# Kernel tuning notes

Hardware: AMD Instinct MI355X
Metric: run time of the kernel (lower is better)

The kernel has to match this reference:

```python
import jax, jax.numpy as jnp
from jax import lax

D_MODEL = 1024
BATCH = 8
SEQ = 4096
DEPTH = 4

GRID_W = 64
CTX_LEN = 256
HEAD_DIM = 64
A_HEADS = 6
A_W = A_HEADS * HEAD_DIM
W_LORA = 64
A_LORA = 64
G_LORA = 128
A_COLS = 3 * A_W + W_LORA + A_LORA + G_LORA
B_GROUPS = 4
B_W = B_GROUPS * HEAD_DIM
CHUNK = 128
B_COLS = 2 * B_W
C_HEADS = 6
C_KV_HEADS = 2
C_GROUP = C_HEADS // C_KV_HEADS
C_W = C_HEADS * HEAD_DIM
C_KV_W = C_KV_HEADS * HEAD_DIM
C_COLS = C_W + 2 * C_KV_W
Q_BLOCK = 128
ROPE_THETA = 10000.0
ROPE_PAIRS = HEAD_DIM // 4
MIX_W = A_W + B_W + C_W
IN_COLS = A_COLS + B_COLS + C_COLS
D_FF = -(-8 * D_MODEL // (3 * 256)) * 256
NORM_EPS = 1e-6
GN_EPS = 64e-5


def rmsnorm(x, g):
    xf = x.astype(jnp.float32)
    y = xf * lax.rsqrt(jnp.mean(xf * xf, axis=-1, keepdims=True) + NORM_EPS)
    return (y * g.astype(jnp.float32)).astype(x.dtype)


def modulate(h, shift, scale):
    return h * (1 + scale) + shift


def swiglu(h, w1, w2):
    gate, up = jnp.split(h @ w1, 2, axis=-1)
    return (jax.nn.silu(gate) * up) @ w2


def short_conv3(z, w):
    zp = jnp.pad(z, ((0, 0), (1, 1), (0, 0)))
    return zp[:, :-2] * w[0] + zp[:, 1:-1] * w[1] + zp[:, 2:] * w[2]


def rope1d(x, ang):
    half = x.shape[-1] // 2
    cos = jnp.cos(ang).astype(x.dtype)
    sin = jnp.sin(ang).astype(x.dtype)
    x1, x2 = x[..., :half], x[..., half:]
    return jnp.concatenate([x1 * cos - x2 * sin, x2 * cos + x1 * sin], axis=-1)


def rope2d(x, ang_row, ang_col):
    half = HEAD_DIM // 2
    return jnp.concatenate([rope1d(x[..., :half], ang_row[None, :, None, :]),
                            rope1d(x[..., half:], ang_col[None, :, None, :])], axis=-1)


def heads(t):
    return t.reshape(t.shape[:-1] + (t.shape[-1] // HEAD_DIM, HEAD_DIM))


def rwkv_prepare(zA, conv, w0, w_up, a0, a_up, g_up, k_k, k_a):
    zA = short_conv3(zA, conv)
    r, k, v, wd, ad, gd = jnp.split(
        zA, [A_W, 2 * A_W, 3 * A_W, 3 * A_W + W_LORA, 3 * A_W + W_LORA + A_LORA], axis=-1)
    w_pre = (w0[:, None, None, :] + jnp.einsum('btr,drc->dbtc', jnp.tanh(wd), w_up)).astype(jnp.float32)
    decay = jnp.exp(-jnp.exp(-jax.nn.softplus(-w_pre) - 0.5))
    a = jax.nn.sigmoid(a0[:, None, None, :] + jnp.einsum('btr,drc->dbtc', ad, a_up))
    g = jax.nn.sigmoid(gd) @ g_up
    kk = heads(k * k_k).astype(jnp.float32)
    kk = kk / jnp.maximum(jnp.sqrt(jnp.sum(kk * kk, axis=-1, keepdims=True)), 1e-12)
    k_dir = k[None] * (1 + (a - 1) * k_a)
    return heads(r), heads(decay), heads(k_dir), heads(v), kk, heads(a), g


def _two_dirs(fwd, bwd):
    return jnp.moveaxis(jnp.stack([fwd, jnp.flip(bwd, axis=1)]).astype(jnp.float32), 2, 0)


def rwkv_scan(r, decay, k_dir, v, kk, a, state0):
    def step(S, inp):
        r_t, w_t, k_t, v_t, kk_t, a_t = inp
        sa = jnp.einsum('dbhij,dbhj->dbhi', S, -kk_t)
        S = S * w_t[..., None, :] + sa[..., :, None] * (kk_t * a_t)[..., None, :] + v_t[..., :, None] * k_t[..., None, :]
        return S, jnp.einsum('dbhij,dbhj->dbhi', S, r_t)
    xs = (_two_dirs(r, r), _two_dirs(decay[0], decay[1]), _two_dirs(k_dir[0], k_dir[1]),
          _two_dirs(v, v), _two_dirs(kk, kk), _two_dirs(a[0], a[1]))
    S, y = lax.scan(step, state0, xs)
    y = jnp.moveaxis(y, 0, 2)
    return y[0] + jnp.flip(y[1], axis=1), S


def rwkv_output(y_sum, r, k_dir, v, g, r_k, ln_g, ln_b, dtype):
    mu = jnp.mean(y_sum, axis=-1, keepdims=True)
    var = jnp.mean(jnp.square(y_sum - mu), axis=-1, keepdims=True)
    yn = ((y_sum - mu) * lax.rsqrt(var + GN_EPS)).reshape(y_sum.shape[:2] + (A_W,))
    yn = yn * ln_g.astype(jnp.float32) + ln_b.astype(jnp.float32)
    bonus = jnp.sum((r[None] * k_dir * r_k).astype(jnp.float32), axis=(0, -1))[..., None] * v.astype(jnp.float32)
    out = (yn + bonus.reshape(yn.shape)) * g.astype(jnp.float32)
    return out.astype(dtype)


def spatial_gate(zB, norm_g, sg_w, sg_b):
    zB = jax.nn.gelu(zB)
    u, v = jnp.split(zB, 2, axis=-1)
    n_b, t = v.shape[:2]
    v = rmsnorm(v.reshape(n_b, t, B_GROUPS, HEAD_DIM), norm_g.reshape(B_GROUPS, HEAD_DIM))
    v = v.reshape(n_b, t // CHUNK, CHUNK, B_GROUPS, HEAD_DIM)
    mixed = jnp.einsum('gpq,bnqgc->bnpgc', sg_w, v) + sg_b.T[:, :, None]
    return u * mixed.reshape(n_b, t, B_W)


def _split_qkv(zC):
    q, k, v = jnp.split(zC, [C_W, C_W + C_KV_W], axis=-1)
    return heads(q), heads(k), heads(v)


def _attend(q, keys, vals):
    s = jnp.einsum('bqhgd,bkhd->bhgqk', q, keys).astype(jnp.float32) * (HEAD_DIM ** -0.5)
    p = jax.nn.softmax(s, axis=-1).astype(vals.dtype)
    return jnp.einsum('bhgqk,bkhd->bqhgd', p, vals)


def gqa_attention(zC, zCc, q_g, k_g, ang_row, ang_col, need_ctx_out):
    q, k, v = _split_qkv(zC)
    qc, kc, vc = _split_qkv(zCc)
    q = rope2d(rmsnorm(q, q_g), ang_row, ang_col)
    k = rope2d(rmsnorm(k, k_g), ang_row, ang_col)
    kc = rmsnorm(kc, k_g)
    k_all = jnp.concatenate([k, kc], axis=1)
    v_all = jnp.concatenate([v, vc], axis=1)
    n_b, t = q.shape[:2]
    qb = q.reshape(n_b, t // Q_BLOCK, Q_BLOCK, C_KV_HEADS, C_GROUP, HEAD_DIM).swapaxes(0, 1)
    o = lax.map(lambda qblk: _attend(qblk, k_all, v_all), qb)
    o = o.swapaxes(0, 1).reshape(n_b, t, C_W)
    oc = None
    if need_ctx_out:
        qc = rmsnorm(qc, q_g).reshape(qc.shape[:2] + (C_KV_HEADS, C_GROUP, HEAD_DIM))
        oc = _attend(qc, kc, vc).reshape(qc.shape[:2] + (C_W,))
    return o, oc


def hybrid_layer(x, xc, c_act, cc_act, ang_row, ang_col, need_ctx_out,
                 n1, n2, ada_w, ada_b, w_in, conv, w0, w_up, a0, a_up, g_up, k_k, k_a, r_k,
                 ln_g, ln_b, sg_norm, sg_w, sg_b, q_g, k_g, w_out, w1, w2):
    sh1, sc1, g1, sh2, sc2, g2 = jnp.split((c_act @ ada_w + ada_b)[:, None, :], 6, axis=-1)
    shc1, scc1, gc1, shc2, scc2, gc2 = jnp.split(cc_act @ ada_w + ada_b, 6, axis=-1)
    z = modulate(rmsnorm(x, n1), sh1, sc1) @ w_in
    zc = modulate(rmsnorm(xc, n1), shc1, scc1) @ w_in
    zA, zB, zC = jnp.split(z, [A_COLS, A_COLS + B_COLS], axis=-1)
    zAc, zBc, zCc = jnp.split(zc, [A_COLS, A_COLS + B_COLS], axis=-1)

    pa = (conv, w0, w_up, a0, a_up, g_up, k_k, k_a)
    rc, dc, kdc, vcc, kkc, ac, gcA = rwkv_prepare(zAc, *pa)
    state0 = jnp.zeros((2, x.shape[0], A_HEADS, HEAD_DIM, HEAD_DIM), jnp.float32)
    yc, state_ctx = rwkv_scan(rc, dc, kdc, vcc, kkc, ac, state0)
    r, d, kd, v, kk, a, gA = rwkv_prepare(zA, *pa)
    y, _ = rwkv_scan(r, d, kd, v, kk, a, state_ctx)
    oA = rwkv_output(y, r, kd, v, gA, r_k, ln_g, ln_b, x.dtype)
    oB = spatial_gate(zB, sg_norm, sg_w, sg_b)
    oC, oCc = gqa_attention(zC, zCc, q_g, k_g, ang_row, ang_col, need_ctx_out)

    x = x + g1 * (jnp.concatenate([oA, oB, oC], axis=-1) @ w_out)
    x = x + g2 * swiglu(modulate(rmsnorm(x, n2), sh2, sc2), w1, w2)
    if need_ctx_out:
        oAc = rwkv_output(yc, rc, kdc, vcc, gcA, r_k, ln_g, ln_b, xc.dtype)
        oBc = spatial_gate(zBc, sg_norm, sg_w, sg_b)
        xc = xc + gc1 * (jnp.concatenate([oAc, oBc, oCc], axis=-1) @ w_out)
        xc = xc + gc2 * swiglu(modulate(rmsnorm(xc, n2), shc2, scc2), w1, w2)
    return x, xc


def setup_inputs(seed: int = 0) -> dict:
    key = jax.random.key(seed)
    ks = jax.random.split(key, 32)
    f32 = jnp.float32

    def nrm(k, shape, scale):
        return jax.random.normal(k, shape, f32) * scale

    conv_base = jnp.array([0.25, 0.8, 0.25], f32)[None, :, None]
    return {
        "x": nrm(ks[0], (BATCH, SEQ, D_MODEL), 1.0),
        "c": nrm(ks[1], (BATCH, D_MODEL), 1.0),
        "ctx": nrm(ks[2], (BATCH, CTX_LEN, D_MODEL), 1.0),
        "c_ctx": nrm(ks[3], (D_MODEL,), 1.0),
        "norm1_g": 1.0 + nrm(ks[4], (DEPTH, D_MODEL), 0.05),
        "norm2_g": 1.0 + nrm(ks[5], (DEPTH, D_MODEL), 0.05),
        "ada_w": nrm(ks[6], (DEPTH, D_MODEL, 6 * D_MODEL), 0.5 * D_MODEL ** -0.5),
        "ada_b": nrm(ks[7], (DEPTH, 6 * D_MODEL), 0.02),
        "w_in": nrm(ks[8], (DEPTH, D_MODEL, IN_COLS), D_MODEL ** -0.5),
        "rwkv_conv": conv_base + nrm(ks[9], (DEPTH, 3, A_COLS), 0.05),
        "rwkv_w0": jax.random.uniform(ks[10], (DEPTH, 2, A_W), f32, -5.0, 0.5),
        "rwkv_w_up": nrm(ks[11], (DEPTH, 2, W_LORA, A_W), 0.5 * W_LORA ** -0.5),
        "rwkv_a0": nrm(ks[12], (DEPTH, 2, A_W), 0.5),
        "rwkv_a_up": nrm(ks[13], (DEPTH, 2, A_LORA, A_W), 0.5 * A_LORA ** -0.5),
        "rwkv_g_up": nrm(ks[14], (DEPTH, G_LORA, A_W), G_LORA ** -0.5),
        "rwkv_k_k": 0.85 + nrm(ks[15], (DEPTH, A_W), 0.05),
        "rwkv_k_a": 1.0 + nrm(ks[16], (DEPTH, A_W), 0.05),
        "rwkv_r_k": nrm(ks[17], (DEPTH, A_HEADS, HEAD_DIM), 0.1),
        "rwkv_ln_g": 1.0 + nrm(ks[18], (DEPTH, A_W), 0.05),
        "rwkv_ln_b": nrm(ks[19], (DEPTH, A_W), 0.02),
        "sg_norm_g": 1.0 + nrm(ks[20], (DEPTH, B_W), 0.05),
        "sg_w": nrm(ks[21], (DEPTH, B_GROUPS, CHUNK, CHUNK), CHUNK ** -0.5),
        "sg_b": 1.0 + nrm(ks[22], (DEPTH, B_GROUPS, CHUNK), 0.05),
        "q_norm_g": 1.0 + nrm(ks[23], (DEPTH, HEAD_DIM), 0.05),
        "k_norm_g": 1.0 + nrm(ks[24], (DEPTH, HEAD_DIM), 0.05),
        "w_out": nrm(ks[25], (DEPTH, MIX_W, D_MODEL), MIX_W ** -0.5),
        "ffn_w1": nrm(ks[26], (DEPTH, D_MODEL, 2 * D_FF), D_MODEL ** -0.5),
        "ffn_w2": nrm(ks[27], (DEPTH, D_FF, D_MODEL), D_FF ** -0.5),
        "final_norm_g": 1.0 + nrm(ks[28], (D_MODEL,), 0.05),
    }


def reference(x, c, ctx, c_ctx, norm1_g, norm2_g, ada_w, ada_b, w_in, rwkv_conv, rwkv_w0, rwkv_w_up,
              rwkv_a0, rwkv_a_up, rwkv_g_up, rwkv_k_k, rwkv_k_a, rwkv_r_k, rwkv_ln_g, rwkv_ln_b,
              sg_norm_g, sg_w, sg_b, q_norm_g, k_norm_g, w_out, ffn_w1, ffn_w2, final_norm_g):
    n_tok = x.shape[1]
    ROWS = n_tok // GRID_W
    row = jnp.repeat(jnp.arange(ROWS, dtype=jnp.float32), GRID_W)
    col = jnp.tile(jnp.arange(GRID_W, dtype=jnp.float32), ROWS)
    inv_freq = ROPE_THETA ** (-jnp.arange(ROPE_PAIRS, dtype=jnp.float32) / ROPE_PAIRS)
    ang_row = row[:, None] * inv_freq[None, :]
    ang_col = col[:, None] * inv_freq[None, :]
    c_act = jax.nn.silu(c)
    cc_act = jax.nn.silu(c_ctx)
# ... rest of the reference not shown
```

## Files before the change

### kernel.hip

```cpp
#include <hip/hip_runtime.h>
#include <hip/hip_bf16.h>
#include <hip/hip_cooperative_groups.h>
#include <cstdio>
namespace cg = cooperative_groups;

typedef __attribute__((ext_vector_type(8))) short bf16x8;
typedef __attribute__((ext_vector_type(4))) float f32x4;
typedef unsigned short u16;
typedef __attribute__((ext_vector_type(2))) float float2v;

#define DEV __device__ __forceinline__
DEV int tid_l() { int t = threadIdx.x; asm volatile("" : "+v"(t)); return t; }
DEV int bid_l() { int b = blockIdx.x; asm volatile("" : "+s"(b)); return b; }

constexpr int DM = 1024, NBATCH = 8, SEQ = 4096, DEPTH = 4, CTXL = 256;
constexpr int MC = NBATCH * CTXL;
constexpr int ML = NBATCH * SEQ;
constexpr int MT = MC + ML;
constexpr int INC = 2560, DFF = 2816;
constexpr int NMT = MT / 128;
#ifndef PROBE_MASK
#define PROBE_MASK 0
#endif
#define SCAN_REP 1
#define ATT_REP 1
#define SG_REP 1

struct P {
  const float *x, *c, *ctx, *c_ctx, *n1g, *n2g, *ada_w, *ada_b, *w_in, *conv, *w0, *w_up, *a0, *a_up, *g_up,
      *k_k, *k_a, *r_k, *ln_g, *ln_b, *sgn, *sg_w, *sg_b, *q_g, *k_g, *w_out, *w1, *w2, *fng;
  float* out;
  u16 *wIn, *wOut, *w1t, *w2t, *wUpT, *aUpT, *gUpT, *sgW;
  float *mods, *rope;
  int* cnt;
  float* xc;
  u16 *act, *z, *h, *vTl, *vTc;
  float *y, *bonus, *invn;
  float *rss1, *rss2, *bz, *bh;
  u16* act2;
};

typedef __attribute__((ext_vector_type(2))) __bf16 bf16x2v;
typedef __attribute__((ext_vector_type(2))) float f32x2v;
DEV unsigned pk2(float a, float b) {
  f32x2v v = {a, b};
  bf16x2v r = __builtin_convertvector(v, bf16x2v);
  return *(unsigned*)&r;
}
DEV u16 f2bf(float f) { return (u16)(pk2(f, 0.f) & 0xffffu); }
DEV float bf2f(u16 h) { return __uint_as_float(((unsigned)h) << 16); }
DEV float sigmoidf_(float x) { return __builtin_amdgcn_rcpf(1.f + __expf(-x)); }
DEV float siluf_(float x) { return x * __builtin_amdgcn_rcpf(1.f + __expf(-x)); }
DEV float geluf_(float x) {
  float u = 0.7978845608028654f * (x + 0.044715f * x * x * x);
  return 0.5f * x * (1.f + tanhf(u));
}
DEV int swz(int r, int ch) { return r * 128 + ((ch ^ ((r >> 1) & 7)) << 4); }

template <int CTRL>
DEV float dppf(float v) {
  return __int_as_float(__builtin_amdgcn_update_dpp(0, __float_as_int(v), CTRL, 0xF, 0xF, false));
}
DEV float red16_sum(float v) {
  v += dppf<0xB1>(v);
  v += dppf<0x4E>(v);
  v += dppf<0x141>(v);
  v += dppf<0x140>(v);
  return v;
}
DEV float red16_max(float v) {
  v = fmaxf(v, dppf<0xB1>(v));
  v = fmaxf(v, dppf<0x4E>(v));
  v = fmaxf(v, dppf<0x141>(v));
  v = fmaxf(v, dppf<0x140>(v));
  return v;
}
DEV float wave_sum(float v) {
#pragma unroll
  for (int o = 32; o >= 1; o >>= 1) v += __shfl_xor(v, o);
  return v;
}
DEV f32x4 mfma16(bf16x8 a, bf16x8 b, f32x4 c) { return __builtin_amdgcn_mfma_f32_16x16x32_bf16(a, b, c, 0, 0, 0); }


DEV void gbar(unsigned* cnt, unsigned& epoch) {
  asm volatile("s_waitcnt vmcnt(0) lgkmcnt(0)" ::: "memory");
  __syncthreads();
  epoch += gridDim.x;
  if (threadIdx.x == 0) {
    __builtin_amdgcn_fence(__ATOMIC_RELEASE, "agent");
    asm volatile("s_waitcnt vmcnt(0)" ::: "memory");
    __hip_atomic_fetch_add(cnt, 1u, __ATOMIC_RELAXED, __HIP_MEMORY_SCOPE_AGENT);
    unsigned sp = 0;
    while (__hip_atomic_load(cnt, __ATOMIC_RELAXED, __HIP_MEMORY_SCOPE_AGENT) < epoch) {
      __builtin_amdgcn_s_sleep(1);
      if (++sp > (1u << 22)) break;
    }
    __builtin_amdgcn_fence(__ATOMIC_ACQUIRE, "agent");
    asm volatile("s_waitcnt vmcnt(0)" ::: "memory");
  }
  __syncthreads();
}

DEV void tr_tile(const float* __restrict__ src, u16* __restrict__ dst, int K, int N, int kt, int nt, bool il, float* lds) {
  const int tid = tid_l();
  const int k0 = kt * 64, n0 = nt * 64;
  {
    const int c = tid & 63, r0 = tid >> 6;
#pragma unroll
    for (int i = 0; i < 16; ++i) {
      int r = r0 + i * 4;
      lds[r * 65 + c] = src[(size_t)(k0 + r) * N + n0 + c];
    }
  }
  __syncthreads();
  {
    const int ch = tid & 7, nn0 = tid >> 3;
#pragma unroll
    for (int i = 0; i < 2; ++i) {
      const int n = nn0 + i * 32;
      const int gn = n0 + n;
      int np = gn;
      if (il) {
        int j = gn < DFF ? gn : gn - DFF;
        np = (j >> 4) * 32 + (j & 15) + (gn < DFF ? 0 : 16);
      }
      const float* sp = lds + (ch * 8) * 65 + n;
      uint4 o;
      o.x = pk2(sp[0 * 65], sp[1 * 65]);
      o.y = pk2(sp[2 * 65], sp[3 * 65]);
      o.z = pk2(sp[4 * 65], sp[5 * 65]);
      o.w = pk2(sp[6 * 65], sp[7 * 65]);
      *(uint4*)(dst + (size_t)np * K + k0 + ch * 8) = o;
    }
  }
  __syncthreads();
}

DEV void phase0(const P& p, char* smem) {
  float* lds = (float*)smem;
  const int tid = tid_l();
  constexpr int C0 = 2560, C1 = C0 + 1024, C2 = C1 + 5632, C3 = C2 + 2816, C4 = C3 + 48, C5 = C4 + 48, C6 = C5 + 48,
                C7 = C6 + 64, C8 = C7 + 384, C9 = C8 + 1;
  for (int it = bid_l(); it < C9; it += gridDim.x) {
    if (it < C6) {
      const float* src; u16* dst; int K, N, kt, nt; bool il = false;
      if (it < C0) {
        int l = it / 640, r = it % 640;
        src = p.w_in + (size_t)l * 1024 * 2560; dst = p.wIn + (size_t)l * 2560 * 1024; K = 1024; N = 2560; kt = r / 40; nt = r % 40;
      } else if (it < C1) {
        int i2 = it - C0, l = i2 / 256, r = i2 % 256;
        src = p.w_out + (size_t)l * 1024 * 1024; dst = p.wOut + (size_t)l * 1024 * 1024; K = 1024; N = 1024; kt = r / 16; nt = r % 16;
      } else if (it < C2) {
        int i2 = it - C1, l = i2 / 1408, r = i2 % 1408;
        src = p.w1 + (size_t)l * 1024 * 5632; dst = p.w1t + (size_t)l * 5632 * 1024; K = 1024; N = 5632; kt = r / 88; nt = r % 88; il = true;
      } else if (it < C3) {
        int i2 = it - C2, l = i2 / 704, r = i2 % 704;
        src = p.w2 + (size_t)l * 2816 * 1024; dst = p.w2t + (size_t)l * 1024 * 2816; K = 2816; N = 1024; kt = r / 16; nt = r % 16;
      } else if (it < C4) {
        int i2 = it - C3, bb = i2 / 6;
        src = p.w_up + (size_t)bb * 64 * 384; dst = p.wUpT + (size_t)bb * 384 * 64; K = 64; N = 384; kt = 0; nt = i2 % 6;
      } else if (it < C5) {
        int i2 = it - C4, bb = i2 / 6;
        src = p.a_up + (size_t)bb * 64 * 384; dst = p.aUpT + (size_t)bb * 384 * 64; K = 64; N = 384; kt = 0; nt = i2 % 6;
      } else {
        int i2 = it - C5, l = i2 / 12, r = i2 % 12;
        src = p.g_up + (size_t)l * 128 * 384; dst = p.gUpT + (size_t)l * 384 * 128; K = 128; N = 384; kt = r / 6; nt = r % 6;
      }
      tr_tile(src, dst, K, N, kt, nt, il, lds);
    } else if (it < C7) {
      int i2 = it - C6;
      for (int i = 0; i < 16; ++i) {
        int e = i2 * 4096 + i * 256 + tid;
        p.sgW[e] = f2bf(p.sg_w[e]);
      }
    } else if (it < C8) {
      int i2 = it - C7, l = i2 / 96, cb = i2 % 96;
      for (int e = tid; e < 9 * 1024; e += 256) {
        int s = e >> 10, k = e & 1023;
        float v = s < 8 ? p.c[s * 1024 + k] : p.c_ctx[k];
        lds[e] = siluf_(v);
      }
      __syncthreads();
      const int col = tid & 63, kq = tid >> 6;
      const int n = cb * 64 + col;
      float acc[9];
#pragma unroll
      for (int s = 0; s < 9; ++s) acc[s] = 0.f;
      const float* wp = p.ada_w + (size_t)l * 1024 * 6144 + n;
#pragma unroll 4
      for (int k = kq * 256; k < kq * 256 + 256; ++k) {
        float w = wp[(size_t)k * 6144];
#pragma unroll
        for (int s = 0; s < 9; ++s) acc[s] += lds[s * 1024 + k] * w;
      }
      __syncthreads();
      float* red = lds + 9216;
#pragma unroll
      for (int s = 0; s < 9; ++s) red[(kq * 9 + s) * 64 + col] = acc[s];
      __syncthreads();
      for (int e = tid; e < 9 * 64; e += 256) {
        int s = e >> 6, cc = e & 63;
        float v = red[(0 * 9 + s) * 64 + cc] + red[(1 * 9 + s) * 64 + cc] + red[(2 * 9 + s) * 64 + cc] + red[(3 * 9 + s) * 64 + cc];
        int nn = cb * 64 + cc;
        p.mods[((size_t)l * 9 + s) * 6144 + nn] = v + p.ada_b[l * 6144 + nn];
      }
      __syncthreads();
    } else {
      for (int e = tid; e < 1024; e += 256) {
        int pos = e >> 4, i = e & 15;
        float inv = powf(10000.f, -(float)i / 16.f);
        float ang = (float)pos * inv;
        p.rope[e * 2] = cosf(ang);
        p.rope[e * 2 + 1] = sinf(ang);
      }
      if (tid < 64) p.cnt[tid] = 0;
    }
  }
}

DEV void norm_phase(const P& p, int l, const float* __restrict__ g, int shoff, int scoff, int row_lo, bool from_input) {
  const int tid = tid_l();
  const int lane = tid & 63;
  const int gw = bid_l() * 4 + (tid >> 6), nw = gridDim.x * 4;
  const float* lat = from_input ? p.x : p.out;
  const float* cx = from_input ? p.ctx : p.xc;
  for (int r0 = row_lo + gw; r0 < MT; r0 += 4 * nw) {
    float4 v[4][4];
#pragma unroll
    for (int u = 0; u < 4; ++u) {
      const int r = r0 + u * nw;
      if (r < MT) {
        const float* src = r < MC ? cx + (size_t)r * DM : lat + (size_t)(r - MC) * DM;
#pragma unroll
        for (int i = 0; i < 4; ++i) v[u][i] = *(const float4*)(src + i * 256 + lane * 4);
      }
    }
#pragma unroll
    for (int u = 0; u < 4; ++u) {
      const int r = r0 + u * nw;
      if (r < MT) {
        const int s = r < MC ? 8 : (r - MC) >> 12;
        const float* md = p.mods + ((size_t)l * 9 + s) * 6144;
        float ss = 0.f;
#pragma unroll
        for (int i = 0; i < 4; ++i) ss += v[u][i].x * v[u][i].x + v[u][i].y * v[u][i].y + v[u][i].z * v[u][i].z + v[u][i].w * v[u][i].w;
        ss = wave_sum(ss);
        const float rstd = rsqrtf(ss * (1.f / DM) + 1e-6f);
#pragma unroll
        for (int i = 0; i < 4; ++i) {
          const int c = i * 256 + lane * 4;
          float4 gg = *(const float4*)(g + c);
          float4 sh = *(const float4*)(md + shoff + c);
          float4 sc = *(const float4*)(md + scoff + c);
          float o0 = v[u][i].x * rstd * gg.x * (1.f + sc.x) + sh.x;
          float o1 = v[u][i].y * rstd * gg.y * (1.f + sc.y) + sh.y;
          float o2 = v[u][i].z * rstd * gg.z * (1.f + sc.z) + sh.z;
          float o3 = v[u][i].w * rstd * gg.w * (1.f + sc.w) + sh.w;
          uint2 o;
          o.x = pk2(o0, o1);
          o.y = pk2(o2, o3);
          *(uint2*)(p.act + (size_t)r * DM + c) = o;
        }
      }
    }
  }
}

DEV void final_norm(const P& p) {
  const int tid = tid_l();
  const int lane = tid & 63;
  const int gw = bid_l() * 4 + (tid >> 6), nw = gridDim.x * 4;
  for (int r0 = gw; r0 < ML; r0 += 4 * nw) {
    float4 v[4][4];
#pragma unroll
    for (int u = 0; u < 4; ++u) {
      const int r = r0 + u * nw;
      if (r < ML) {
#pragma unroll
        for (int i = 0; i < 4; ++i) v[u][i] = *(const float4*)(p.out + (size_t)r * DM + i * 256 + lane * 4);
      }
    }
#pragma unroll
    for (int u = 0; u < 4; ++u) {
      const int r = r0 + u * nw;
      if (r < ML) {
        const float rstd = rsqrtf(p.rss1[MC + r] * (1.f / DM) + 1e-6f);
#pragma unroll
        for (int i = 0; i < 4; ++i) {
          const int c = i * 256 + lane * 4;
          float4 gg = *(const float4*)(p.fng + c);
          float4 o;
          o.x = v[u][i].x * rstd * gg.x;
          o.y = v[u][i].y * rstd * gg.y;
          o.z = v[u][i].z * rstd * gg.z;
          o.w = v[u][i].w * rstd * gg.w;
          *(float4*)(p.out + (size_t)r * DM + c) = o;
        }
      }
// ... 243 lines not shown
              yv[ni][1] = acc[mi][ni][1] * rstd * gv[ni].y;
              yv[ni][2] = acc[mi][ni][2] * rstd * gv[ni].z;
              yv[ni][3] = acc[mi][ni][3] * rstd * gv[ni].w;
            }
            if (r >= MC) {
              const int tt = (r - MC) & 4095;
              const int prow = tt >> 6, pcol = tt & 63;
              const float* rr_ = p.rope + (prow * 16 + quad * 4) * 2;
              const float* rc_ = p.rope + (pcol * 16 + quad * 4) * 2;
              const float4 ra = *(const float4*)rr_, rb = *(const float4*)(rr_ + 4);
              const float4 ca = *(const float4*)rc_, cb = *(const float4*)(rc_ + 4);
              const float cr[4] = {ra.x, ra.z, rb.x, rb.z}, sr[4] = {ra.y, ra.w, rb.y, rb.w};
              const float cc[4] = {ca.x, ca.z, cb.x, cb.z}, sc[4] = {ca.y, ca.w, cb.y, cb.w};
#pragma unroll
              for (int j = 0; j < 4; ++j) {
                const float a0 = yv[0][j] * cr[j] - yv[1][j] * sr[j], a1 = yv[1][j] * cr[j] + yv[0][j] * sr[j];
                const float a2 = yv[2][j] * cc[j] - yv[3][j] * sc[j], a3 = yv[3][j] * cc[j] + yv[2][j] * sc[j];
                yv[0][j] = a0; yv[1][j] = a1; yv[2][j] = a2; yv[3][j] = a3;
              }
            }
#pragma unroll
            for (int ni = 0; ni < 4; ++ni)
              *(uint2*)(p.z + (size_t)r * INC + cw0 + ni * 16 + quad * 4) =
                  make_uint2(pk2(yv[ni][0] * qs, yv[ni][1] * qs), pk2(yv[ni][2] * qs, yv[ni][3] * qs));
            __builtin_amdgcn_sched_barrier(0);
          }
        } else {
          const int kvh = hh - 8;
#pragma unroll
          for (int mi = 0; mi < 4; ++mi) {
            const int r = em0 + wr * 64 + mi * 16 + l15;
            u16* vb;
            int vstride;
            if (r < MC) { vb = p.vTc + ((size_t)(((r >> 8) * 2 + kvh) * 64)) * CTXL + (r & 255); vstride = CTXL; }
            else { const int rr = r - MC; vb = p.vTl + ((size_t)(((rr >> 12) * 2 + kvh) * 64)) * SEQ + (rr & 4095); vstride = SEQ; }
#pragma unroll
            for (int ni = 0; ni < 4; ++ni)
#pragma unroll
              for (int j = 0; j < 4; ++j) vb[(size_t)(ni * 16 + quad * 4 + j) * vstride] = f2bf(acc[mi][ni][j]);
            __builtin_amdgcn_sched_barrier(0);
          }
        }
      }
    } else if constexpr (EPI == EPI_RES) {
      const int s = em0 < MC ? 8 : (em0 - MC) >> 12;
      const float* gate = p.mods + ((size_t)l * 9 + s) * 6144 + goff;
      float4 gv[4], gm[4];
#pragma unroll
      for (int ni = 0; ni < 4; ++ni) {
        gv[ni] = *(const float4*)(gate + cw0 + ni * 16 + quad * 4);
        gm[ni] = make_float4(0.f, 0.f, 0.f, 0.f);
        if (gx.aout) {
          const float4 g4 = *(const float4*)(gx.gnext + cw0 + ni * 16 + quad * 4);
          const float4 s4 = *(const float4*)(p.mods + ((size_t)gx.lmod * 9 + s) * 6144 + gx.scoff + cw0 + ni * 16 + quad * 4);
          gm[ni] = make_float4(g4.x * (1.f + s4.x), g4.y * (1.f + s4.y), g4.z * (1.f + s4.z), g4.w * (1.f + s4.w));
        }
      }
#pragma unroll
      for (int mi = 0; mi < 4; ++mi) {
        const int r = em0 + wr * 64 + mi * 16 + l15;
        const float* src;
        if (l == 0 && goff == 2048) src = r < MC ? p.ctx + (size_t)r * DM : p.x + (size_t)(r - MC) * DM;
        else src = r < MC ? p.xc + (size_t)r * DM : p.out + (size_t)(r - MC) * DM;
        float* dst = r < MC ? p.xc + (size_t)r * DM : p.out + (size_t)(r - MC) * DM;
        float ssq = 0.f;
#pragma unroll
        for (int ni = 0; ni < 4; ++ni) {
          const int c = cw0 + ni * 16 + quad * 4;
          const float4 xv = *(const float4*)(src + c);
          float4 o;
          o.x = xv.x + gv[ni].x * acc[mi][ni][0];
          o.y = xv.y + gv[ni].y * acc[mi][ni][1];
          o.z = xv.z + gv[ni].z * acc[mi][ni][2];
          o.w = xv.w + gv[ni].w * acc[mi][ni][3];
          *(float4*)(dst + c) = o;
          ssq += o.x * o.x + o.y * o.y + o.z * o.z + o.w * o.w;
          if (gx.aout) {
            *(uint2*)(gx.aout + (size_t)r * DM + c) =
                make_uint2(pk2(o.x * gm[ni].x, o.y * gm[ni].y), pk2(o.z * gm[ni].z, o.w * gm[ni].w));
          }
        }
        ssq += __shfl_xor(ssq, 16);
        ssq += __shfl_xor(ssq, 32);
        if (quad == 0) unsafeAtomicAdd(gx.rss_acc + r, ssq);
        __builtin_amdgcn_sched_barrier(0);
      }
    } else {
      const int hc0 = (en0 >> 1) + wc * 32;
#pragma unroll
      for (int mi = 0; mi < 4; ++mi) {
        const int r = em0 + wr * 64 + mi * 16 + l15;
#pragma unroll
        for (int pp = 0; pp < 2; ++pp) {
          float hv[4];
#pragma unroll
          for (int j = 0; j < 4; ++j) hv[j] = siluf_(acc[mi][2 * pp][j]) * acc[mi][2 * pp + 1][j];
          *(uint2*)(p.h + (size_t)r * DFF + hc0 + pp * 16 + quad * 4) = make_uint2(pk2(hv[0], hv[1]), pk2(hv[2], hv[3]));
        }
        __builtin_amdgcn_sched_barrier(0);
      }
    }
  }
}
#undef G_GL
#undef G_LS
#undef G_COMPUTE
#undef G_MAP

template <int LPR>
DEV float red_lpr(float v) {
  v += dppf<0xB1>(v);
  v += dppf<0x4E>(v);
  if (LPR >= 8) v += dppf<0x141>(v);
  if (LPR >= 16) v += dppf<0x140>(v);
  return v;
}

constexpr int SCAN_LPR = 8;
constexpr int SCAN_RPB = 256 / SCAN_LPR;
constexpr int SCAN_NPART = 64 / SCAN_RPB;
constexpr int SCAN_JL = 64 / SCAN_LPR;
constexpr int SCAN_ITEMS = 96 * SCAN_NPART;

DEV float red8_sum(float v) {
  v += dppf<0xB1>(v);
  v += dppf<0x4E>(v);
  v += dppf<0x141>(v);
  return v;
}
DEV float tanh_fast(float x) {
  float e = __expf(2.f * x);
  return 1.f - 2.f * __builtin_amdgcn_rcpf(1.f + e);
}

struct ChunkPos { int len, rowbase, tlo; };
DEV ChunkPos chunk_pos(int c, int d, int b) {
  ChunkPos cp;
  const int s0 = c * 16;
  int pos0;
  if (s0 < 256) { cp.len = 256; pos0 = s0; cp.rowbase = b * 256; }
  else { cp.len = 4096; pos0 = s0 - 256; cp.rowbase = MC + b * 4096; }
  cp.tlo = d ? (cp.len - 16 - pos0) : pos0;
  return cp;
}

constexpr int SC_R = 0, SC_KD = 12288, SC_V = 24576, SC_W = 30720, SC_KA = 38912, SC_NKK = 47104;

DEV void cvt8(const uint4 u, float4& lo, float4& hi) {
  lo.x = __uint_as_float(u.x << 16); lo.y = __uint_as_float(u.x & 0xffff0000u);
  lo.z = __uint_as_float(u.y << 16); lo.w = __uint_as_float(u.y & 0xffff0000u);
  hi.x = __uint_as_float(u.z << 16); hi.y = __uint_as_float(u.z & 0xffff0000u);
  hi.z = __uint_as_float(u.w << 16); hi.w = __uint_as_float(u.w & 0xffff0000u);
}

DEV void scan_item(const P& p, int l, int item, char* smem) {
  const int tid = tid_l(), lane = tid & 63, wid = tid >> 6, l15 = lane & 15, quad = lane >> 4;
  constexpr int LPR = SCAN_LPR, RPB = SCAN_RPB, JL = SCAN_JL, NV = RPB / 8;
  const int scan = item / SCAN_NPART, part = item % SCAN_NPART;
  const int d = scan / 48, b = (scan % 48) / 6, h = scan % 6;
  const int rloc = tid / LPR, jq = tid % LPR;
  const int irow = part * RPB + rloc;
  const int j0 = jq * JL;

  const int c_ts = (tid & 127) >> 3, c_ch = tid & 7;
  const int c_col = (tid < 128 ? 0 : 384) + h * 64 + c_ch * 8;
  const int v_ts = tid / NV, v_ch = tid % NV;
  const int v_col = 768 + h * 64 + part * RPB + v_ch * 8;
// ... 451 lines not shown
    const int hh = it % 6;
    const int m0 = mt * 128;
    bf16x8 a[2][4];
#pragma unroll
    for (int mi = 0; mi < 2; ++mi)
#pragma unroll
      for (int ks = 0; ks < 4; ++ks)
        a[mi][ks] = *(const bf16x8*)(p.z + (size_t)(m0 + wid * 32 + mi * 16 + l15) * INC + 1280 + ks * 32 + quad * 8);
    {
      f32x4 acc[2][4];
#pragma unroll
      for (int mi = 0; mi < 2; ++mi)
#pragma unroll
        for (int ni = 0; ni < 4; ++ni) acc[mi][ni] = f32x4{0.f, 0.f, 0.f, 0.f};
#pragma unroll
      for (int ks = 0; ks < 4; ++ks) {
        bf16x8 bb[4];
#pragma unroll
        for (int ni = 0; ni < 4; ++ni)
          bb[ni] = *(const bf16x8*)(p.gUpT + ((size_t)l * 384 + hh * 64 + ni * 16 + l15) * 128 + ks * 32 + quad * 8);
#pragma unroll
        for (int mi = 0; mi < 2; ++mi)
#pragma unroll
          for (int ni = 0; ni < 4; ++ni) acc[mi][ni] = mfma16(bb[ni], a[mi][ks], acc[mi][ni]);
      }
      float4 lg[4], lb[4];
#pragma unroll
      for (int ni = 0; ni < 4; ++ni) {
        lg[ni] = *(const float4*)(p.ln_g + l * 384 + hh * 64 + ni * 16 + quad * 4);
        lb[ni] = *(const float4*)(p.ln_b + l * 384 + hh * 64 + ni * 16 + quad * 4);
      }
#pragma unroll
      for (int mi = 0; mi < 2; ++mi) {
        const int r = m0 + wid * 32 + mi * 16 + l15;
        float4 ys[4];
        uint2 vraw[4];
        float sm = 0.f;
#pragma unroll
        for (int ni = 0; ni < 4; ++ni) {
          const int c = hh * 64 + ni * 16 + quad * 4;
          const float4 y0 = *(const float4*)(p.y + (size_t)r * 384 + c);
          const float4 y1 = *(const float4*)(p.y + ((size_t)MT + r) * 384 + c);
          ys[ni] = make_float4(y0.x + y1.x, y0.y + y1.y, y0.z + y1.z, y0.w + y1.w);
          vraw[ni] = *(const uint2*)(p.z + (size_t)r * INC + 768 + c);
          sm += (ys[ni].x + ys[ni].y) + (ys[ni].z + ys[ni].w);
        }
        const float4 bq0 = *(const float4*)(p.bonus + (size_t)r * 48 + hh * 4);
        const float4 bq1 = *(const float4*)(p.bonus + (size_t)r * 48 + (6 + hh) * 4);
        const float bon = (bq0.x + bq0.y) + (bq0.z + bq0.w) + (bq1.x + bq1.y) + (bq1.z + bq1.w);
        sm += __shfl_xor(sm, 16);
        sm += __shfl_xor(sm, 32);
        const float mean = sm * (1.f / 64.f);
        float vs = 0.f;
#pragma unroll
        for (int ni = 0; ni < 4; ++ni) {
          ys[ni].x -= mean; ys[ni].y -= mean; ys[ni].z -= mean; ys[ni].w -= mean;
          vs += ys[ni].x * ys[ni].x + ys[ni].y * ys[ni].y + ys[ni].z * ys[ni].z + ys[ni].w * ys[ni].w;
        }
        vs += __shfl_xor(vs, 16);
        vs += __shfl_xor(vs, 32);
        const float rstd = rsqrtf(vs * (1.f / 64.f) + 64e-5f);
#pragma unroll
        for (int ni = 0; ni < 4; ++ni) {
          const int c = hh * 64 + ni * 16 + quad * 4;
          const float v0 = __uint_as_float(vraw[ni].x << 16), v1 = __uint_as_float(vraw[ni].x & 0xffff0000u);
          const float v2 = __uint_as_float(vraw[ni].y << 16), v3 = __uint_as_float(vraw[ni].y & 0xffff0000u);
          const float o0 = (ys[ni].x * rstd * lg[ni].x + lb[ni].x + bon * v0) * acc[mi][ni][0];
          const float o1 = (ys[ni].y * rstd * lg[ni].y + lb[ni].y + bon * v1) * acc[mi][ni][1];
          const float o2 = (ys[ni].z * rstd * lg[ni].z + lb[ni].z + bon * v2) * acc[mi][ni][2];
          const float o3 = (ys[ni].w * rstd * lg[ni].w + lb[ni].w + bon * v3) * acc[mi][ni][3];
          *(uint2*)(p.act + (size_t)r * DM + c) = make_uint2(pk2(o0, o1), pk2(o2, o3));
        }
        __builtin_amdgcn_sched_barrier(0);
      }
    }
  }
}

DEV uint2 ld8(const u16* q) { return *(const uint2*)q; }
DEV void up4(const uint2 u, float (&f)[4]) {
  f[0] = __uint_as_float(u.x << 16); f[1] = __uint_as_float(u.x & 0xffff0000u);
  f[2] = __uint_as_float(u.y << 16); f[3] = __uint_as_float(u.y & 0xffff0000u);
}
DEV void prep_phase(const P& p, int l, unsigned* bcnt, unsigned& epoch) {
  const int tid = tid_l(), lane = tid & 63, l15 = lane & 15;
  const int nb = gridDim.x, bid = bid_l();
  constexpr int NR = 8;
  const int rpb = (((MT + nb - 1) / nb) + NR - 1) & ~(NR - 1);
  const int ra = bid * rpb;
  const int rb = min(ra + rpb, MT);
  const bool active = ra < MT;
  const bool has1 = tid < 96;
  const int col0 = tid * 4, col1 = 1024 + tid * 4;
  uint2 hp0 = make_uint2(0, 0), hn0 = hp0, hp1 = hp0, hn1 = hp0;
  if (active) {
    if (ra > 0) { hp0 = ld8(p.z + (size_t)(ra - 1) * INC + col0); if (has1) hp1 = ld8(p.z + (size_t)(ra - 1) * INC + col1); }
    if (rb < MT) { hn0 = ld8(p.z + (size_t)rb * INC + col0); if (has1) hn1 = ld8(p.z + (size_t)rb * INC + col1); }
  }
  gbar(bcnt, epoch);
  if (!active) return;
  const float* cw = p.conv + (size_t)l * 3 * 1408;
#pragma unroll 1
  for (int pass = 0; pass < 2; ++pass) {
    if (pass == 1 && !has1) break;
    const int col = pass ? col1 : col0;
    const int typ = col < 1152 ? 0 : (col < 1216 ? 1 : (col < 1280 ? 0 : 2));
    const bool isk = col >= 384 && col < 768;
    float c0[4], c1[4], c2[4], kk4[4];
#pragma unroll
    for (int e = 0; e < 4; ++e) {
      c0[e] = cw[col + e]; c1[e] = cw[1408 + col + e]; c2[e] = cw[2816 + col + e];
      kk4[e] = isk ? p.k_k[l * 384 + (col - 384) + e] : 0.f;
    }
    const int hh = isk ? (col - 384) >> 6 : 0;
    u16* zc = p.z + col;
    uint2 prev = pass ? hp1 : hp0;
    const uint2 halo_n = pass ? hn1 : hn0;
    uint2 cur = ld8(zc + (size_t)ra * INC);
    for (int r = ra; r < rb; r += NR) {
      uint2 w[NR + 2];
      w[0] = prev;
      w[1] = cur;
#pragma unroll
      for (int q = 0; q < NR; ++q) {
        const int rr = r + 1 + q;
        w[q + 2] = rr < rb ? ld8(zc + (size_t)rr * INC) : halo_n;
      }
#pragma unroll
      for (int q = 0; q < NR; ++q) {
        const int rr = r + q;
        const uint2 xp = w[q], xc = w[q + 1], xn = w[q + 2];
        const int tt = rr < MC ? (rr & 255) : ((rr - MC) & 4095);
        const int len = rr < MC ? 256 : 4096;
        const float mp = tt > 0 ? 1.f : 0.f, mn = tt < len - 1 ? 1.f : 0.f;
        float fp[4], fc[4], fn[4], o[4];
        up4(xp, fp); up4(xc, fc); up4(xn, fn);
#pragma unroll
        for (int e = 0; e < 4; ++e) {
          float v = fc[e] * c1[e] + mp * (fp[e] * c0[e]) + mn * (fn[e] * c2[e]);
          if (typ == 1) v = tanh_fast(v);
          else if (typ == 2) v = sigmoidf_(v);
          o[e] = v;
        }
        if (isk) {
          float q0 = o[0] * kk4[0], q1 = o[1] * kk4[1], q2 = o[2] * kk4[2], q3 = o[3] * kk4[3];
          float ss = red16_sum(q0 * q0 + q1 * q1 + q2 * q2 + q3 * q3);
          if (l15 == 0 && rr < rb) p.invn[(size_t)rr * 8 + hh] = 1.f / fmaxf(sqrtf(ss), 1e-12f);
        }
        if (rr < rb) *(uint2*)(zc + (size_t)rr * INC) = make_uint2(pk2(o[0], o[1]), pk2(o[2], o[3]));
      }
      prev = w[NR];
      cur = w[NR + 1];
    }
  }
}

__global__ void __launch_bounds__(256, 2) fwd_megakernel(P p, int ph_lo, int ph_hi) {
  __shared__ __attribute__((aligned(16))) char smem[65536 - 64];
  cg::grid_group grid = cg::this_grid();
  unsigned* bcnt = (unsigned*)(p.cnt + 32);
  unsigned epoch = 0;
  for (int ph = ph_lo; ph < ph_hi; ++ph) {
    if (ph > ph_lo) {
      if (ph == ph_lo + 1) grid.sync();
      else gbar(bcnt, epoch);
    }
    if (ph == 0) { phase0(p, smem); continue; }
    if (ph == 1) { phase0b(p, smem); continue; }
    if (ph == 2 + 6 * DEPTH) { final_norm(p); continue; }
    const int l = (ph - 2) / 6, sub = (ph - 2) % 6;
    const bool last = (l == DEPTH - 1);
    const int mt_lo = last ? 16 : 0;
    GX g0{};
    g0.rss_acc = nullptr; g0.aout = nullptr; g0.gnext = nullptr; g0.lmod = 0; g0.scoff = 0;
    if (sub == 0) {
      gemm_phase<EPI_Z>(p, l, p.act, DM, p.wIn + (size_t)l * 2560 * 1024, 1024, 20, 0, 0, smem, g0, 0);
    } else if (sub == 1) {
      prep_phase(p, l, bcnt, epoch);
      gbar(bcnt, epoch);
      mix_phase(p, l, smem, l);
    } else if (sub == 2) {
      apost_phase(p, l, mt_lo, smem);
    } else if (sub == 3 || sub == 5) {
      const bool g4 = sub == 5;
      GX gx{};
      gx.rss_acc = g4 ? p.rss1 : p.rss2;
      gx.aout = g4 ? (last ? nullptr : p.act) : p.act2;
      gx.gnext = g4 ? p.n1g + (last ? 0 : (l + 1) * DM) : p.n2g + l * DM;
      gx.lmod = g4 ? (last ? l : l + 1) : l;
      gx.scoff = g4 ? 1024 : 4096;
      gemm_phase<EPI_RES>(p, l, g4 ? p.h : p.act, g4 ? DFF : DM,
                          g4 ? p.w2t + (size_t)l * 1024 * 2816 : p.wOut + (size_t)l * 1024 * 1024, g4 ? 2816 : 1024, 8, mt_lo,
                          g4 ? 5120 : 2048, smem, gx, 0);
    } else {
      gemm_phase<EPI_SWIGLU>(p, l, p.act2, DM, p.w1t + (size_t)l * 5632 * 1024, 1024, 44, mt_lo, 0, smem, g0, 0);
    }
  }
}

extern "C" void kernel_launch(void* const* d_in, const int* in_sizes, int n_in, void* d_out, int out_size, void* d_ws,
                              size_t ws_size, hipStream_t stream) {
  static int grid_blocks = 0;
  if (!grid_blocks) {
    int dev = 0, cus = 0, per_cu = 0;
    hipGetDevice(&dev);
    hipDeviceGetAttribute(&cus, hipDeviceAttributeMultiprocessorCount, dev);
    hipOccupancyMaxActiveBlocksPerMultiprocessor(&per_cu, fwd_megakernel, 256, 0);
    if (per_cu > 2) per_cu = 2;
    if (per_cu < 1) per_cu = 1;
    grid_blocks = cus * per_cu;
  }
  P p{};
  const float* const* in = (const float* const*)d_in;
  p.x = in[0]; p.c = in[1]; p.ctx = in[2]; p.c_ctx = in[3]; p.n1g = in[4]; p.n2g = in[5]; p.ada_w = in[6]; p.ada_b = in[7];
  p.w_in = in[8]; p.conv = in[9]; p.w0 = in[10]; p.w_up = in[11]; p.a0 = in[12]; p.a_up = in[13]; p.g_up = in[14];
  p.k_k = in[15]; p.k_a = in[16]; p.r_k = in[17]; p.ln_g = in[18]; p.ln_b = in[19]; p.sgn = in[20]; p.sg_w = in[21];
  p.sg_b = in[22]; p.q_g = in[23]; p.k_g = in[24]; p.w_out = in[25]; p.w1 = in[26]; p.w2 = in[27]; p.fng = in[28];
  p.out = (float*)d_out;
  char* ws = (char*)d_ws;
  size_t off = 0;
  auto take = [&](size_t bytes) { char* r = ws + off; off += (bytes + 255) & ~(size_t)255; return r; };
  p.wIn = (u16*)take((size_t)4 * 2560 * 1024 * 2);
  p.wOut = (u16*)take((size_t)4 * 1024 * 1024 * 2);
  p.w1t = (u16*)take((size_t)4 * 5632 * 1024 * 2);
  p.w2t = (u16*)take((size_t)4 * 1024 * 2816 * 2);
  p.wUpT = (u16*)take((size_t)8 * 384 * 64 * 2);
  p.aUpT = (u16*)take((size_t)8 * 384 * 64 * 2);
  p.gUpT = (u16*)take((size_t)4 * 384 * 128 * 2);
  p.sgW = (u16*)take((size_t)16 * 128 * 128 * 2);
  p.mods = (float*)take((size_t)4 * 9 * 6144 * 4);
  p.rope = (float*)take(2048 * 4);
  p.cnt = (int*)take(256);
  p.xc = (float*)take((size_t)MC * DM * 4);
  p.act = (u16*)take((size_t)MT * DM * 2);
  p.z = (u16*)take((size_t)MT * DFF * 2);
  p.h = p.z;
  p.vTl = (u16*)take((size_t)16 * 64 * SEQ * 2);
  p.vTc = (u16*)take((size_t)16 * 64 * CTXL * 2);
  p.y = (float*)take((size_t)2 * MT * 384 * 4);
  p.bonus = (float*)take((size_t)MT * 48 * 4);
  p.invn = (float*)take((size_t)MT * 8 * 4);
  p.rss1 = (float*)take((size_t)MT * 4);
  p.rss2 = (float*)take((size_t)MT * 4);
  p.bz = (float*)take((size_t)4 * 9 * 2560 * 4);
  p.bh = (float*)take((size_t)4 * 9 * 5632 * 4);
  p.act2 = (u16*)p.y;
  if (off > ws_size) { fprintf(stderr, "workspace too small: need %zu have %zu\n", off, ws_size); return; }
  int ph_lo = 0, ph_hi = 3 + 6 * DEPTH;
  void* args[] = {&p, &ph_lo, &ph_hi};
  hipError_t e = hipLaunchCooperativeKernel((void*)fwd_megakernel, dim3(grid_blocks), dim3(256), args, 0, stream);
  if (e != hipSuccess) fprintf(stderr, "cooperative launch failed: %s (grid %d)\n", hipGetErrorString(e), grid_blocks);
}
```

Measured before the change: 11.56 ms.

## Replace flat grid barrier with hierarchical per-XCD two-level barrier

Swaps the single global atomic-counter grid barrier for a two-level scheme. Blocks first arrive on a counter for their own XCD, and only the last arriver per XCD touches a top-level counter, then releases local waiters through a per-XCD generation word. The aim is to cut contention and cross-die atomic traffic at each of the many phase barriers in the megakernel. It adds a lazy discovery step that counts blocks per XCD, timeout handling, and workspace zeroing in phase0, at the risk of subtle correctness issues in the generation logic.

After: 10.90 ms. 1.06x faster.

```diff
diff --git a/kernel.hip b/kernel.hip
--- a/kernel.hip
+++ b/kernel.hip
@@ -33,6 +33,7 @@
   u16 *wIn, *wOut, *w1t, *w2t, *wUpT, *aUpT, *gUpT, *sgW;
   float *mods, *rope;
   int* cnt;
+  unsigned* xbar;
   float* xc;
   u16 *act, *z, *h, *vTl, *vTc;
   float *y, *bonus, *invn;
@@ -83,21 +84,63 @@
 DEV f32x4 mfma16(bf16x8 a, bf16x8 b, f32x4 c) { return __builtin_amdgcn_mfma_f32_16x16x32_bf16(a, b, c, 0, 0, 0); }
 
 
-DEV void gbar(unsigned* cnt, unsigned& epoch) {
-  asm volatile("s_waitcnt vmcnt(0) lgkmcnt(0)" ::: "memory");
+#define XB_TMO      128
+#define XB_XCNT(j)  (256  + 64 * (j))
+#define XB_XSUB(j)  (1280 + 64 * (j))
+#define XB_XGEN(j)  (2304 + 64 * (j))
+#define XB_TOP      3328
+#define XB_TOPGEN   3392
+#define XCD_BAR_WORDS 3456
+#define XB_SPIN_CAP (1u << 20)
+DEV unsigned xb_ld(unsigned* q) { return __hip_atomic_load(q, __ATOMIC_RELAXED, __HIP_MEMORY_SCOPE_AGENT); }
+DEV unsigned xb_add(unsigned* q, unsigned v) { return __hip_atomic_fetch_add(q, v, __ATOMIC_RELAXED, __HIP_MEMORY_SCOPE_AGENT); }
+DEV unsigned xb_xcc_id() { return (unsigned)__builtin_amdgcn_s_getreg((3 << 11) | 20) & 0xFu; }
+#define XB_SPIN(cond, bar) do { unsigned _sp = 0; while (cond) { __builtin_amdgcn_s_sleep(1); \
+    if ((++_sp & 255u) == 0u) { if (xb_ld(&(bar)[XB_TMO])) break; if (_sp > XB_SPIN_CAP) { atomicAdd(&(bar)[XB_TMO], 1u); break; } } } } while (0)
+struct XcdBarrier { unsigned* bar; unsigned x; unsigned nloc, nx; };
+DEV XcdBarrier xcd_barrier_post(unsigned* bar) {
+  XcdBarrier b; b.bar = bar; b.x = xb_xcc_id(); b.nloc = 0u; b.nx = 0u;
+  if (threadIdx.x == 0) (void)xb_add(&bar[XB_XCNT(b.x)], 1u);
+  return b;
+}
+DEV void xcd_barrier_complete(unsigned* bar, unsigned x, unsigned& nloc, unsigned& nx) {
+  const unsigned G = gridDim.x * gridDim.y * gridDim.z;
+  unsigned sum, cnt, mine, sp = 0u;
+  for (;;) {
+    sum = 0u; cnt = 0u; mine = 0u;
+#pragma unroll
+    for (unsigned j = 0; j < 16; ++j) { const unsigned c = xb_ld(&bar[XB_XCNT(j)]); sum += c; cnt += (c > 0u) ? 1u : 0u; mine = (j == x) ? c : mine; }
+    if (sum == G) break;
+    __builtin_amdgcn_s_sleep(1);
+    if ((++sp & 255u) == 0u) { if (xb_ld(&bar[XB_TMO])) break; if (sp > XB_SPIN_CAP) { atomicAdd(&bar[XB_TMO], 1u); break; } }
+  }
+  nloc = mine > 0u ? mine : 1u; nx = cnt > 0u ? cnt : 1u;
+}
+DEV void xcd_barrier(XcdBarrier& b) {
+  asm volatile("s_waitcnt vmcnt(0)" ::: "memory");
   __syncthreads();
-  epoch += gridDim.x;
   if (threadIdx.x == 0) {
-    __builtin_amdgcn_fence(__ATOMIC_RELEASE, "agent");
-    asm volatile("s_waitcnt vmcnt(0)" ::: "memory");
-    __hip_atomic_fetch_add(cnt, 1u, __ATOMIC_RELAXED, __HIP_MEMORY_SCOPE_AGENT);
-    unsigned sp = 0;
-    while (__hip_atomic_load(cnt, __ATOMIC_RELAXED, __HIP_MEMORY_SCOPE_AGENT) < epoch) {
-      __builtin_amdgcn_s_sleep(1);
-      if (++sp > (1u << 22)) break;
-    }
-    __builtin_amdgcn_fence(__ATOMIC_ACQUIRE, "agent");
-    asm volatile("s_waitcnt vmcnt(0)" ::: "memory");
+    unsigned* bar = b.bar;
+    __builtin_amdgcn_s_waitcnt(0);
+    if (b.nloc == 0u) xcd_barrier_complete(bar, b.x, b.nloc, b.nx);
+    const unsigned nloc = b.nloc, nx = b.nx;
+    const unsigned old = xb_add(&bar[XB_XSUB(b.x)], 1u);
+    const unsigned gen = old / nloc;
+    if (old + 1u == (gen + 1u) * nloc) {
+      __builtin_amdgcn_fence(__ATOMIC_RELEASE, "agent");
+      asm volatile("s_waitcnt vmcnt(0)" ::: "memory");
+      const unsigned og = xb_add(&bar[XB_TOP], 1u);
+      const unsigned tg = og / nx;
+      if (og + 1u == (tg + 1u) * nx) xb_add(&bar[XB_TOPGEN], 1u);
+      else XB_SPIN(xb_ld(&bar[XB_TOPGEN]) == tg, bar);
+      __builtin_amdgcn_fence(__ATOMIC_ACQUIRE, "agent");
+      xb_add(&bar[XB_XGEN(b.x)], 1u);
+      asm volatile("s_waitcnt vmcnt(0)" ::: "memory");
+    } else {
+      XB_SPIN(xb_ld(&bar[XB_XGEN(b.x)]) == gen, bar);
+      __builtin_amdgcn_fence(__ATOMIC_ACQUIRE, "agent");
+      asm volatile("s_waitcnt vmcnt(0)" ::: "memory");
+    }
   }
   __syncthreads();
 }
@@ -215,6 +258,7 @@
         p.rope[e * 2 + 1] = sinf(ang);
       }
       if (tid < 64) p.cnt[tid] = 0;
+      for (int e = tid; e < XCD_BAR_WORDS; e += 256) p.xbar[e] = 0u;
     }
   }
 }
@@ -624,7 +668,10 @@
         }
         ssq += __shfl_xor(ssq, 16);
         ssq += __shfl_xor(ssq, 32);
-        if (quad == 0) unsafeAtomicAdd(gx.rss_acc + r, ssq);
+        if (quad == 0) {
+          const float old_ = unsafeAtomicAdd(gx.rss_acc + r, ssq);
+          asm volatile("" ::"v"(old_));
+        }
         __builtin_amdgcn_sched_barrier(0);
       }
     } else {
@@ -1242,7 +1289,7 @@
   f[0] = __uint_as_float(u.x << 16); f[1] = __uint_as_float(u.x & 0xffff0000u);
   f[2] = __uint_as_float(u.y << 16); f[3] = __uint_as_float(u.y & 0xffff0000u);
 }
-DEV void prep_phase(const P& p, int l, unsigned* bcnt, unsigned& epoch) {
+DEV void prep_phase(const P& p, int l, XcdBarrier& xb) {
   const int tid = tid_l(), lane = tid & 63, l15 = lane & 15;
   const int nb = gridDim.x, bid = bid_l();
   constexpr int NR = 8;
@@ -1257,7 +1304,7 @@
     if (ra > 0) { hp0 = ld8(p.z + (size_t)(ra - 1) * INC + col0); if (has1) hp1 = ld8(p.z + (size_t)(ra - 1) * INC + col1); }
     if (rb < MT) { hn0 = ld8(p.z + (size_t)rb * INC + col0); if (has1) hn1 = ld8(p.z + (size_t)rb * INC + col1); }
   }
-  gbar(bcnt, epoch);
+  xcd_barrier(xb);
   if (!active) return;
   const float* cw = p.conv + (size_t)l * 3 * 1408;
 #pragma unroll 1
@@ -1316,14 +1363,18 @@
 }
 
 __global__ void __launch_bounds__(256, 2) fwd_megakernel(P p, int ph_lo, int ph_hi) {
-  __shared__ __attribute__((aligned(16))) char smem[65536 - 64];
+  __shared__ __attribute__((aligned(16))) char smem[65536 - 16];
   cg::grid_group grid = cg::this_grid();
-  unsigned* bcnt = (unsigned*)(p.cnt + 32);
-  unsigned epoch = 0;
+  XcdBarrier xb;
+  xb.bar = p.xbar; xb.x = 0; xb.nloc = 0u; xb.nx = 0u;
   for (int ph = ph_lo; ph < ph_hi; ++ph) {
     if (ph > ph_lo) {
-      if (ph == ph_lo + 1) grid.sync();
-      else gbar(bcnt, epoch);
+      if (ph == ph_lo + 1) {
+        grid.sync();
+        xb = xcd_barrier_post(p.xbar);
+      } else {
+        xcd_barrier(xb);
+      }
     }
     if (ph == 0) { phase0(p, smem); continue; }
     if (ph == 1) { phase0b(p, smem); continue; }
@@ -1336,8 +1387,8 @@
     if (sub == 0) {
       gemm_phase<EPI_Z>(p, l, p.act, DM, p.wIn + (size_t)l * 2560 * 1024, 1024, 20, 0, 0, smem, g0, 0);
     } else if (sub == 1) {
-      prep_phase(p, l, bcnt, epoch);
-      gbar(bcnt, epoch);
+      prep_phase(p, l, xb);
+      xcd_barrier(xb);
       mix_phase(p, l, smem, l);
     } else if (sub == 2) {
       apost_phase(p, l, mt_lo, smem);
@@ -1391,6 +1442,7 @@
   p.mods = (float*)take((size_t)4 * 9 * 6144 * 4);
   p.rope = (float*)take(2048 * 4);
   p.cnt = (int*)take(256);
+  p.xbar = (unsigned*)take((size_t)XCD_BAR_WORDS * 4);
   p.xc = (float*)take((size_t)MC * DM * 4);
   p.act = (u16*)take((size_t)MT * DM * 2);
   p.z = (u16*)take((size_t)MT * DFF * 2);
```
